# Optimization experiments

Measured on AMD Instinct MI355X. Metric: run time of the kernel, lower is better.

## Reference

```python
"""Hybrid post-norm (DeepNorm) decoder layer with parallel head groups.

Each layer applies three post-normalised sub-layers to the residual stream x:
  1. hybrid token mixer: one combined input projection D_MODEL -> 3072 columns, split into
     a Conformer convolution group (GLU -> causal depthwise conv width 31 -> LayerNorm -> swish)
     and a RetNet retention group (rotary q/k, multi-scale exponential decay, chunkwise-recurrent
     form, per-head GroupNorm, swish output gate); the two group outputs (512 + 512 channels) are
     concatenated and mapped by one output projection.
  2. cross-attention (4 heads) from every position into 256 memory tokens `mem`.
  3. dense squared-ReLU MLP (hidden 4 * D_MODEL).
  Residual rule for each sub-layer: x <- LayerNorm(alpha * x + f(x)), alpha = (2*DEPTH)^(1/4).
Inputs : x (BATCH, SEQ, D_MODEL), mem (BATCH, 256, D_MODEL), per-layer weights stacked on a
         leading DEPTH axis.
Output : (BATCH, SEQ, D_MODEL).
"""
import jax, jax.numpy as jnp
from jax import lax

D_MODEL = 1024
BATCH = 8
SEQ = 4096
DEPTH = 1

N_MEM = 256
CONV_WIDTH = D_MODEL // 2
CONV_KERNEL = 31
RET_WIDTH = D_MODEL - CONV_WIDTH
RET_HEADS = 4
RET_HEAD_DIM = RET_WIDTH // RET_HEADS
RET_CHUNK = 128
ROPE_BASE = 10000.0
IN_COLS = 2 * CONV_WIDTH + 4 * RET_WIDTH
SPLITS = (CONV_WIDTH, 2 * CONV_WIDTH, 2 * CONV_WIDTH + RET_WIDTH,
          2 * CONV_WIDTH + 2 * RET_WIDTH, 2 * CONV_WIDTH + 3 * RET_WIDTH)
XATTN_HEADS = 4
XATTN_HEAD_DIM = D_MODEL // XATTN_HEADS
D_FF = 4 * D_MODEL
LN_EPS = 1e-5
DN_ALPHA = (2.0 * DEPTH) ** 0.25
DN_BETA = (8.0 * DEPTH) ** -0.25


def layer_norm(x, g, b):
    xf = x.astype(jnp.float32)
    mu = jnp.mean(xf, axis=-1, keepdims=True)
    var = jnp.mean(jnp.square(xf - mu), axis=-1, keepdims=True)
    y = (xf - mu) * lax.rsqrt(var + LN_EPS)
    return (y * g.astype(jnp.float32) + b.astype(jnp.float32)).astype(x.dtype)


def rotary(t, pos):
    half = t.shape[-1] // 2
    inv = ROPE_BASE ** (-jnp.linspace(0.0, 1.0, half, dtype=jnp.float32))
    ang = pos[:, None] * inv[None, :]
    cos = jnp.cos(ang)[None, :, None, :].astype(t.dtype)
    sin = jnp.sin(ang)[None, :, None, :].astype(t.dtype)
    t1, t2 = t[..., :half], t[..., half:]
    return jnp.concatenate([t1 * cos - t2 * sin, t2 * cos + t1 * sin], axis=-1)


def retention_chunkwise(q, k, v):
    B, S, H, d = q.shape
    C = RET_CHUNK
    n_chunks = S // C
    log_g = jnp.log(1.0 - 2.0 ** (-5.0 - jnp.arange(H, dtype=jnp.float32)))
    idx = jnp.arange(C, dtype=jnp.float32)
    rel = idx[:, None] - idx[None, :]
    decay = jnp.where(rel >= 0, jnp.exp(log_g[:, None, None] * jnp.maximum(rel, 0.0)), 0.0)
    q_dec = jnp.exp(log_g[:, None] * (idx + 1.0))
    k_dec = jnp.exp(log_g[:, None] * (C - 1.0 - idx))
    chunk_dec = jnp.exp(log_g * C)

    def to_chunks(t):
        return t.reshape(B, n_chunks, C, H, d).transpose(1, 0, 3, 2, 4)

    def step(state, qkv):
        qc, kc, vc = qkv
        scores = jnp.einsum('bhnd,bhmd->bhnm', qc, kc) * decay[None]
        intra = jnp.einsum('bhnm,bhmd->bhnd', scores, vc)
        cross = jnp.einsum('bhnd,bhde->bhne', qc * q_dec[None, :, :, None], state)
        new_state = state * chunk_dec[None, :, None, None] + jnp.einsum(
            'bhmd,bhme->bhde', kc * k_dec[None, :, :, None], vc)
        return new_state, intra + cross

    state0 = jnp.zeros((B, H, d, d), jnp.float32)
    _, out = lax.scan(step, state0, (to_chunks(q), to_chunks(k), to_chunks(v)))
    return out.transpose(1, 0, 3, 2, 4).reshape(B, S, H, d)


def hybrid_mixer(x, w_in, conv_w, conv_b, conv_ln_g, conv_ln_b, ret_gn_g, ret_gn_b, w_out):
    B, S, _ = x.shape
    h = x @ w_in
    a, b, q, k, v, g = jnp.split(h, SPLITS, axis=-1)
    u = a * jax.nn.sigmoid(b)
    u = lax.conv_general_dilated(
        u, conv_w[:, None, :].astype(u.dtype), window_strides=(1,),
        padding=[(CONV_KERNEL - 1, 0)], dimension_numbers=('NWC', 'WIO', 'NWC'),
        feature_group_count=CONV_WIDTH) + conv_b
    conv_out = jax.nn.silu(layer_norm(u, conv_ln_g, conv_ln_b))
    pos = jnp.arange(S, dtype=jnp.float32)
    q = rotary(q.reshape(B, S, RET_HEADS, RET_HEAD_DIM), pos) * (RET_HEAD_DIM ** -0.5)
    k = rotary(k.reshape(B, S, RET_HEADS, RET_HEAD_DIM), pos)
    v = v.reshape(B, S, RET_HEADS, RET_HEAD_DIM)
    y = retention_chunkwise(q.astype(jnp.float32), k.astype(jnp.float32), v.astype(jnp.float32))
    mu = jnp.mean(y, axis=-1, keepdims=True)
    var = jnp.mean(jnp.square(y - mu), axis=-1, keepdims=True)
    y = ((y - mu) * lax.rsqrt(var + LN_EPS)).reshape(B, S, RET_WIDTH)
    y = y * ret_gn_g.astype(jnp.float32) + ret_gn_b.astype(jnp.float32)
    ret_out = jax.nn.silu(g) * y.astype(x.dtype)
    return jnp.concatenate([conv_out, ret_out], axis=-1) @ w_out


def memory_cross_attention(x, mem, w_xq, w_xk, w_xv, w_xo):
    B, S, D = x.shape
    M = mem.shape[1]
    q = (x @ w_xq).reshape(B, S, XATTN_HEADS, XATTN_HEAD_DIM)
    k = (mem @ w_xk).reshape(B, M, XATTN_HEADS, XATTN_HEAD_DIM)
    v = (mem @ w_xv).reshape(B, M, XATTN_HEADS, XATTN_HEAD_DIM)
    s = jnp.einsum('bshd,bmhd->bhsm', q, k).astype(jnp.float32) * (XATTN_HEAD_DIM ** -0.5)
    p = jax.nn.softmax(s, axis=-1).astype(x.dtype)
    o = jnp.einsum('bhsm,bmhd->bshd', p, v).reshape(B, S, D)
    return o @ w_xo


def squared_relu_mlp(x, w_up, w_down):
    return jnp.square(jax.nn.relu(x @ w_up)) @ w_down


def setup_inputs(seed: int = 0) -> dict:
    key = jax.random.key(seed)
    ks = jax.random.split(key, 22)
    f32 = jnp.float32
    L, D = DEPTH, D_MODEL

    def dense(k, shape, fan_in, scale=1.0):
        return jax.random.normal(k, shape, f32) * (scale * fan_in ** -0.5)

    def gain(k, shape):
        return 1.0 + 0.02 * jax.random.normal(k, shape, f32)

    def bias(k, shape):
        return 0.02 * jax.random.normal(k, shape, f32)

    return {
        'x': jax.random.normal(ks[0], (BATCH, SEQ, D), f32),
        'mem': jax.random.normal(ks[1], (BATCH, N_MEM, D), f32),
        'w_in': dense(ks[2], (L, D, IN_COLS), D),
        'conv_w': dense(ks[3], (L, CONV_KERNEL, CONV_WIDTH), CONV_KERNEL),
        'conv_b': bias(ks[4], (L, CONV_WIDTH)),
        'conv_ln_g': gain(ks[5], (L, CONV_WIDTH)),
        'conv_ln_b': bias(ks[6], (L, CONV_WIDTH)),
        'ret_gn_g': gain(ks[7], (L, RET_WIDTH)),
        'ret_gn_b': bias(ks[8], (L, RET_WIDTH)),
        'w_out': dense(ks[9], (L, D, D), D, DN_BETA),
        'ln1_g': gain(ks[10], (L, D)),
        'ln1_b': bias(ks[11], (L, D)),
        'w_xq': dense(ks[12], (L, D, D), D),
        'w_xk': dense(ks[13], (L, D, D), D),
        'w_xv': dense(ks[14], (L, D, D), D, DN_BETA),
        'w_xo': dense(ks[15], (L, D, D), D, DN_BETA),
        'ln2_g': gain(ks[16], (L, D)),
        'ln2_b': bias(ks[17], (L, D)),
        'w_up': dense(ks[18], (L, D, D_FF), D, DN_BETA),
        'w_down': dense(ks[19], (L, D_FF, D), D_FF, DN_BETA),
        'ln3_g': gain(ks[20], (L, D)),
        'ln3_b': bias(ks[21], (L, D)),
    }


def reference(x, mem, w_in, conv_w, conv_b, conv_ln_g, conv_ln_b, ret_gn_g, ret_gn_b, w_out,
              ln1_g, ln1_b, w_xq, w_xk, w_xv, w_xo, ln2_g, ln2_b, w_up, w_down, ln3_g, ln3_b):
    for l in range(DEPTH):
        mix = hybrid_mixer(x, w_in[l], conv_w[l], conv_b[l], conv_ln_g[l], conv_ln_b[l],
                           ret_gn_g[l], ret_gn_b[l], w_out[l])
        x = layer_norm(DN_ALPHA * x + mix, ln1_g[l], ln1_b[l])
        xa = memory_cross_attention(x, mem, w_xq[l], w_xk[l], w_xv[l], w_xo[l])
        x = layer_norm(DN_ALPHA * x + xa, ln2_g[l], ln2_b[l])
        ff = squared_relu_mlp(x, w_up[l], w_down[l])
        x = layer_norm(DN_ALPHA * x + ff, ln3_g[l], ln3_b[l])
    return x
```

## Files before the change

kernel.hip:

```cpp
#include <hip/hip_runtime.h>
#include <hip/hip_cooperative_groups.h>
#include <cstdio>
#include <cstdint>
namespace cg = cooperative_groups;
namespace pg8 {
#define PG8_LAS __attribute__((address_space(3)))
typedef unsigned short bf16_t;
typedef short bf16x8 __attribute__((ext_vector_type(8)));
typedef float f32x4 __attribute__((ext_vector_type(4)));
typedef unsigned u32x4 __attribute__((ext_vector_type(4)));
constexpr int BM = 256, BK = 64, HALF = 128, HTB = HALF * BK * 2  , STAGE_BYTES = 8 * HTB, NXCD = 8, WGM = 8;

__host__ __device__ __forceinline__ int lds_byte(int r, int c) { const int st = (r >> 4) * 2 + (c >> 5), rr = r & 15, cc = c & 31, ob = rr * 64 + cc * 2; return st * 1024 + (ob ^ (((ob >> 9) & 1) << 5)); }
__host__ __device__ __forceinline__ void stage_rc(int b, int& R, int& C) { const int st = b / 1024, sb = b % 1024, swz = sb ^ (((sb >> 9) & 1) << 5); R = (st >> 1) * 16 + swz / 64; C = (st & 1) * 32 + (swz % 64) / 2; }
__host__ __device__ __forceinline__ int perm32(int rho) { const int n = rho >> 4, i = rho & 15; return 8 * (i >> 2) + 4 * n + (i & 3); }

struct Unit { int pm, pn; };
struct Gemm { const bf16_t* A; const bf16_t* Bt; int M, N, K; };

struct StaticOrder {
    int nM, nN, nwg, G, c;
    __host__ __device__ void init(int M, int N, int G_, int c_) { nM = M / BM; nN = N / BM; nwg = nM * nN; G = G_; c = c_; }
    __host__ __device__ bool next(int i, Unit& u) const {
        const long L = (long)i * G + c; if (L >= nwg) return false;
// ... 279 lines not shown
        if (r < I_SQ) { p0_transpose_item(A.in[13], 1024, 1024, (bf16*)(ws + WS_WXK), scr, r, lane); continue; } r -= I_SQ;
        if (r < I_SQ) { p0_transpose_item(A.in[14], 1024, 1024, (bf16*)(ws + WS_WXV), scr, r, lane); continue; } r -= I_SQ;
        if (r < I_SQ) { p0_transpose_item(A.in[15], 1024, 1024, (bf16*)(ws + WS_WXO), scr, r, lane); continue; } r -= I_SQ;
        if (r < I_UP) { p0_transpose_item(A.in[18], 1024, 4096, (bf16*)(ws + WS_WUP), scr, r, lane); continue; } r -= I_UP;
        p0_transpose_item(A.in[19], 4096, 1024, (bf16*)(ws + WS_WDN), scr, r, lane);
    }
    const int gt = vcu * 512 + tid, NT = G * 512;
    cvt_rows(A.in[0], (bf16*)(ws + WS_XB), T * DM / 8, gt, NT);
    cvt_rows(A.in[1], (bf16*)(ws + WS_MEMB), MEMT * DM / 8, gt, NT);
    float* cosT = (float*)(ws + WS_ROPE); float* sinT = cosT + SEQ * 64;
    for (int i = gt; i < SEQ * 64; i += NT) {
        const int pos = i >> 6, j = i & 63;
        const float ang = (float)pos * ROPE_INV[j];
        const double a = (double)ang; const double kq = rint(a * 0.63661977236758134308);
        const double r = a - kq * 1.57079632679489661923; const double r2 = r * r;
        double s = -2.5052108385441718775e-08; s = s * r2 + 2.7557319223985890653e-06; s = s * r2 - 1.9841269841269841270e-04; s = s * r2 + 8.3333333333333333333e-03; s = s * r2 - 1.6666666666666666667e-01; s = s * r2 * r + r;
        double c = 2.0876756987868098979e-09; c = c * r2 - 2.7557319223985890653e-07; c = c * r2 + 2.4801587301587301587e-05; c = c * r2 - 1.3888888888888888889e-03; c = c * r2 + 4.1666666666666666667e-02; c = c * r2 - 0.5; c = c * r2 + 1.0;
        const int q = ((int)kq) & 3;
        const double sv = (q == 0) ? s : (q == 1) ? c : (q == 2) ? -s : -c;
        const double cv = (q == 0) ? c : (q == 1) ? -s : (q == 2) ? -c : s;
        cosT[i] = (float)cv; sinT[i] = (float)sv;
    }
}

__device__ __forceinline__ void ln_phase(float* io, const float* g, const float* b, bf16* ob, int vcu, int G, int wave, int lane) {
    const int gw = vcu * NWAVES + wave, NGW = G * NWAVES;
    f32x4 gv[4], bv[4];
#pragma unroll
    for (int j = 0; j < 4; ++j) { gv[j] = *(const f32x4*)(g + 4 * (lane + 64 * j)); bv[j] = *(const f32x4*)(b + 4 * (lane + 64 * j)); }
    for (int m = gw; m < T; m += NGW) {
        f32x4* xr = (f32x4*)(io + (size_t)m * DM) + lane;
        f32x4 v[4]; float s = 0.f;
#pragma unroll
        for (int j = 0; j < 4; ++j) { v[j] = xr[64 * j]; s += (v[j].x + v[j].y) + (v[j].z + v[j].w); }
        const float mean = wave_sum(s) * (1.f / DM); float s2 = 0.f;
#pragma unroll
        for (int j = 0; j < 4; ++j) { v[j] = v[j] - mean; s2 += (v[j].x * v[j].x + v[j].y * v[j].y) + (v[j].z * v[j].z + v[j].w * v[j].w); }
        const float rstd = 1.f / sqrtf(wave_sum(s2) * (1.f / DM) + LN_EPS);
#pragma unroll
        for (int j = 0; j < 4; ++j) { v[j] = v[j] * rstd * gv[j] + bv[j]; xr[64 * j] = v[j]; }
        if (ob) { unsigned long long* o8 = (unsigned long long*)(ob + (size_t)m * DM) + lane;
#pragma unroll
            for (int j = 0; j < 4; ++j) o8[64 * j] = (unsigned long long)pk2(v[j].x, v[j].y) | ((unsigned long long)pk2(v[j].z, v[j].w) << 32); }
    }
}

__device__ __forceinline__ void conv_phase(const Args& A, LAS unsigned char* lds, int vcu, int G, int tid, int wave, int lane) {
    const bf16* h = (const bf16*)(A.ws + WS_H); bf16* cat = (bf16*)(A.ws + WS_CAT);
    const float* conv_w = A.in[3]; const int c = tid;
    float w[CKW];
#pragma unroll
    for (int j = 0; j < CKW; ++j) w[j] = conv_w[j * CW + c];
    const float bias = A.in[4][c];
    LAS float* ybuf = (LAS float*)lds;
    f32x4 g0 = *(const f32x4*)(A.in[5] + 8 * lane), g1 = *(const f32x4*)(A.in[5] + 8 * lane + 4);
    f32x4 b0 = *(const f32x4*)(A.in[6] + 8 * lane), b1 = *(const f32x4*)(A.in[6] + 8 * lane + 4);
    for (int unit = vcu; unit < NB * (SEQ / 32); unit += G) {
        const int b = unit / (SEQ / 32), t0 = (unit % (SEQ / 32)) * 32;
        float u[62];
        const bf16* hp = h + ((long)b * SEQ + t0 - 30) * (long)INC + c;
#pragma unroll
        for (int i = 0; i < 62; ++i) {
            if (t0 - 30 + i >= 0) { const float a = bf1(hp[(long)i * INC + COL_A]), bb = bf1(hp[(long)i * INC + COL_B]); u[i] = a * sigmoidf_(bb); }
            else u[i] = 0.f;
        }
#pragma unroll
        for (int tt = 0; tt < 32; ++tt) { float y = bias;
#pragma unroll
            for (int j = 0; j < CKW; ++j) y += w[j] * u[tt + j];
            ybuf[tt * CW + c] = y; }
        __syncthreads();
#pragma unroll
        for (int k = 0; k < 4; ++k) { const int tt = 4 * wave + k;
            const LAS f32x4* yr = (const LAS f32x4*)(ybuf + tt * CW) + 2 * lane;
            f32x4 v0 = yr[0], v1 = yr[1];
            const float mean = wave_sum((v0.x + v0.y) + (v0.z + v0.w) + (v1.x + v1.y) + (v1.z + v1.w)) * (1.f / CW);
            v0 = v0 - mean; v1 = v1 - mean;
            const float var = wave_sum((v0.x * v0.x + v0.y * v0.y) + (v0.z * v0.z + v0.w * v0.w) + (v1.x * v1.x + v1.y * v1.y) + (v1.z * v1.z + v1.w * v1.w)) * (1.f / CW);
            const float rstd = 1.f / sqrtf(var + LN_EPS);
            v0 = v0 * rstd * g0 + b0; v1 = v1 * rstd * g1 + b1;
#pragma unroll
            for (int e = 0; e < 4; ++e) { v0[e] = v0[e] * sigmoidf_(v0[e]); v1[e] = v1[e] * sigmoidf_(v1[e]); }
            v4u o; o.x = pk2(v0.x, v0.y); o.y = pk2(v0.z, v0.w); o.z = pk2(v1.x, v1.y); o.w = pk2(v1.z, v1.w);
            *(v4u*)(cat + ((size_t)b * SEQ + t0 + tt) * DM + 8 * lane) = o; }
        __syncthreads();
    }
}

constexpr int RP = 136;
template <bool TRANSPOSED, bool KDEC>
__device__ __forceinline__ void stage_rot(const bf16* h, size_t row0, int col0, int pos0, const float* cosT, const float* sinT, float sc, float lg2, LAS bf16* dst, int tid) {
#pragma unroll
    for (int k = 0; k < 2; ++k) {
        const int item = tid + 512 * k; const int m = item & 127, i = item >> 7;
        const bf16* hp = h + (row0 + m) * INC + col0 + 8 * i;
        const v4u k1 = *(const v4u*)hp, k2 = *(const v4u*)(hp + 64);
        const float* cp = cosT + (size_t)(pos0 + m) * 64 + 8 * i; const float* sp = sinT + (size_t)(pos0 + m) * 64 + 8 * i;
        const f32x4 c0 = *(const f32x4*)cp, c1 = *(const f32x4*)(cp + 4), s0 = *(const f32x4*)sp, s1 = *(const f32x4*)(sp + 4);
        float a[8], bq[8], cs[8], sn[8];
        a[0] = bflo(k1.x); a[1] = bfhi(k1.x); a[2] = bflo(k1.y); a[3] = bfhi(k1.y); a[4] = bflo(k1.z); a[5] = bfhi(k1.z); a[6] = bflo(k1.w); a[7] = bfhi(k1.w);
        bq[0] = bflo(k2.x); bq[1] = bfhi(k2.x); bq[2] = bflo(k2.y); bq[3] = bfhi(k2.y); bq[4] = bflo(k2.z); bq[5] = bfhi(k2.z); bq[6] = bflo(k2.w); bq[7] = bfhi(k2.w);
        cs[0] = c0.x; cs[1] = c0.y; cs[2] = c0.z; cs[3] = c0.w; cs[4] = c1.x; cs[5] = c1.y; cs[6] = c1.z; cs[7] = c1.w;
        sn[0] = s0.x; sn[1] = s0.y; sn[2] = s0.z; sn[3] = s0.w; sn[4] = s1.x; sn[5] = s1.y; sn[6] = s1.z; sn[7] = s1.w;
        float scl = sc; if (KDEC) scl *= exp2f(lg2 * (float)(127 - m));
        float o1[8], o2[8];
#pragma unroll
        for (int j = 0; j < 8; ++j) { o1[j] = (a[j] * cs[j] - bq[j] * sn[j]) * scl; o2[j] = (bq[j] * cs[j] + a[j] * sn[j]) * scl; }
        if (TRANSPOSED) {
#pragma unroll
            for (int j = 0; j < 8; ++j) { dst[(8 * i + j) * RP + m] = (bf16)f2bf(o1[j]); dst[(64 + 8 * i + j) * RP + m] = (bf16)f2bf(o2[j]); }
        } else {
            v4u w1, w2; w1.x = pk2(o1[0], o1[1]); w1.y = pk2(o1[2], o1[3]); w1.z = pk2(o1[4], o1[5]); w1.w = pk2(o1[6], o1[7]);
            w2.x = pk2(o2[0], o2[1]); w2.y = pk2(o2[2], o2[3]); w2.z = pk2(o2[4], o2[5]); w2.w = pk2(o2[6], o2[7]);
            *(LAS v4u*)(dst + m * RP + 8 * i) = w1; *(LAS v4u*)(dst + m * RP + 64 + 8 * i) = w2;
        }
    }
}
__device__ __forceinline__ void stage_vT(const bf16* h, size_t row0, int col0, LAS bf16* dst, int tid) {
#pragma unroll
    for (int k = 0; k < 4; ++k) {
        const int item = tid + 512 * k; const int m = item & 127, i = item >> 7;
        const v4u v = *(const v4u*)(h + (row0 + m) * INC + col0 + 8 * i);
        LAS bf16* d = dst + (8 * i) * RP + m;
        d[0 * RP] = (bf16)(v.x & 0xffffu); d[1 * RP] = (bf16)(v.x >> 16); d[2 * RP] = (bf16)(v.y & 0xffffu); d[3 * RP] = (bf16)(v.y >> 16);
        d[4 * RP] = (bf16)(v.z & 0xffffu); d[5 * RP] = (bf16)(v.z >> 16); d[6 * RP] = (bf16)(v.w & 0xffffu); d[7 * RP] = (bf16)(v.w >> 16);
    }
}
__device__ __forceinline__ float head_lg2(int hd) { return log2f(1.0f - exp2f(-5.0f - (float)hd)); }

__device__ __forceinline__ void ret_kv_phase(const Args& A, LAS unsigned char* lds, int vcu, int G, int tid, int wave, int lane) {
    const bf16* h = (const bf16*)(A.ws + WS_H); float* KV = (float*)(A.ws + WS_KV);
    const float* cosT = (const float*)(A.ws + WS_ROPE); const float* sinT = cosT + SEQ * 64;
    LAS bf16* KT = (LAS bf16*)lds; LAS bf16* VT = KT + 128 * RP;
    const int fr = lane & 15, fq = lane >> 4;
    for (int unit = vcu; unit < NB * RH * NCH; unit += G) {
        const int c = unit % NCH, hd = (unit / NCH) % RH, b = unit / (NCH * RH);
        const size_t row0 = (size_t)b * SEQ + c * RC;
        stage_rot<true, true>(h, row0, COL_K + hd * RD, c * RC, cosT, sinT, 1.0f, head_lg2(hd), KT, tid);
        stage_vT(h, row0, COL_V + hd * RD, VT, tid);
        __syncthreads();
        bf16x8 af[4];
#pragma unroll
        for (int km = 0; km < 4; ++km) af[km] = *(const LAS bf16x8*)(KT + (16 * wave + fr) * RP + 8 * fq + 32 * km);
        float* outp = KV + (size_t)unit * (RD * RD);
#pragma unroll
        for (int et = 0; et < 8; ++et) { f32x4 acc = {0.f, 0.f, 0.f, 0.f};
#pragma unroll
            for (int km = 0; km < 4; ++km) { const bf16x8 bfr = *(const LAS bf16x8*)(VT + (16 * et + fr) * RP + 8 * fq + 32 * km);
                acc = __builtin_amdgcn_mfma_f32_16x16x32_bf16(af[km], bfr, acc, 0, 0, 0); }
            *(f32x4*)(outp + (16 * et + fr) * RD + 16 * wave + 4 * fq) = acc; }
        __syncthreads();
    }
}
__device__ __forceinline__ void ret_scan_phase(const Args& A, int vcu, int G, int tid) {
    const float* KV = (const float*)(A.ws + WS_KV); bf16* SB = (bf16*)(A.ws + WS_SBF);
    const int gt = vcu * 512 + tid, NT = G * 512;
    for (int idx = gt; idx < NB * RH * (RD * RD / 4); idx += NT) {
        const int bh = idx >> 12, e4 = idx & 4095, hd = bh & 3;
        const float gC = exp2f(head_lg2(hd) * 128.0f);
        f32x4 st = {0.f, 0.f, 0.f, 0.f};
        const float* kp = KV + (size_t)bh * NCH * (RD * RD) + 4 * e4; bf16* sp = SB + (size_t)bh * NCH * (RD * RD) + 4 * e4;
#pragma unroll 8
        for (int c = 0; c < NCH; ++c) {
            v2u o; o.x = pk2(st.x, st.y); o.y = pk2(st.z, st.w); *(v2u*)(sp + (size_t)c * (RD * RD)) = o;
            const f32x4 kv = *(const f32x4*)(kp + (size_t)c * (RD * RD)); st = st * gC + kv; }
    }
}
__device__ __forceinline__ void ret_out_phase(const Args& A, LAS unsigned char* lds, int vcu, int G, int tid, int wave, int lane) {
    const bf16* h = (const bf16*)(A.ws + WS_H); const bf16* SB = (const bf16*)(A.ws + WS_SBF); bf16* cat = (bf16*)(A.ws + WS_CAT);
    const float* cosT = (const float*)(A.ws + WS_ROPE); const float* sinT = cosT + SEQ * 64;
    const float* gng = A.in[7]; const float* gnb = A.in[8];
    LAS bf16* Qs = (LAS bf16*)lds; LAS bf16* Ks = Qs + 128 * RP; LAS bf16* VT = Ks + 128 * RP; LAS bf16* ST = VT + 128 * RP;
    const int fr = lane & 15, fq = lane >> 4;
    for (int unit = vcu; unit < NB * RH * NCH; unit += G) {
        const int c = unit % NCH, hd = (unit / NCH) % RH, b = unit / (NCH * RH);
        const size_t row0 = (size_t)b * SEQ + c * RC; const float lg2 = head_lg2(hd);
        stage_rot<false, false>(h, row0, COL_Q + hd * RD, c * RC, cosT, sinT, 0.08838834764831845f, 0.f, Qs, tid);
        stage_rot<false, false>(h, row0, COL_K + hd * RD, c * RC, cosT, sinT, 1.0f, 0.f, Ks, tid);
        stage_vT(h, row0, COL_V + hd * RD, VT, tid);
        { const bf16* sp = SB + (size_t)unit * (RD * RD);
#pragma unroll
          for (int k = 0; k < 4; ++k) { const int item = tid + 512 * k; const int e = item >> 4, i = item & 15;
              *(LAS v4u*)(ST + e * RP + 8 * i) = *(const v4u*)(sp + e * RD + 8 * i); } }
        __syncthreads();
        bf16x8 qf[4];
#pragma unroll
        for (int kd = 0; kd < 4; ++kd) qf[kd] = *(const LAS bf16x8*)(Qs + (16 * wave + fr) * RP + 8 * fq + 32 * kd);
        v2u pk[8];
        const int n = 16 * wave + fr;
#pragma unroll
        for (int mt = 0; mt < 8; ++mt) {
            if (mt <= wave) {
                f32x4 s = {0.f, 0.f, 0.f, 0.f};
#pragma unroll
                for (int kd = 0; kd < 4; ++kd) { const bf16x8 kf = *(const LAS bf16x8*)(Ks + (16 * mt + fr) * RP + 8 * fq + 32 * kd);
                    s = __builtin_amdgcn_mfma_f32_16x16x32_bf16(kf, qf[kd], s, 0, 0, 0); }
                float p[4];
#pragma unroll
                for (int r = 0; r < 4; ++r) { const int m = 16 * mt + 4 * fq + r; const int rel = n - m; p[r] = (rel >= 0) ? s[r] * exp2f(lg2 * (float)rel) : 0.f; }
                pk[mt].x = pk2(p[0], p[1]); pk[mt].y = pk2(p[2], p[3]);
            } else { pk[mt].x = 0u; pk[mt].y = 0u; }
        }
        f32x4 yi[8], yc[8];
#pragma unroll
        for (int et = 0; et < 8; ++et) { yi[et] = (f32x4){0.f, 0.f, 0.f, 0.f}; yc[et] = (f32x4){0.f, 0.f, 0.f, 0.f}; }
#pragma unroll
        for (int kt = 0; kt < 4; ++kt) {
            if (2 * kt <= wave) {
                bf16x8 pf = __builtin_bit_cast(bf16x8, (v4u){pk[2 * kt].x, pk[2 * kt].y, pk[2 * kt + 1].x, pk[2 * kt + 1].y});
#pragma unroll
                for (int et = 0; et < 8; ++et) {
                    const LAS bf16* vp = VT + (16 * et + fr) * RP + 32 * kt + 4 * fq;
                    const v2u v0 = *(const LAS v2u*)vp, v1 = *(const LAS v2u*)(vp + 16);
                    const bf16x8 vf = __builtin_bit_cast(bf16x8, (v4u){v0.x, v0.y, v1.x, v1.y});
                    yi[et] = __builtin_amdgcn_mfma_f32_16x16x32_bf16(vf, pf, yi[et], 0, 0, 0); }
            }
        }
#pragma unroll
        for (int kd = 0; kd < 4; ++kd)
#pragma unroll
            for (int et = 0; et < 8; ++et) { const bf16x8 sf = *(const LAS bf16x8*)(ST + (16 * et + fr) * RP + 8 * fq + 32 * kd);
                yc[et] = __builtin_amdgcn_mfma_f32_16x16x32_bf16(sf, qf[kd], yc[et], 0, 0, 0); }
        const float qdec = exp2f(lg2 * (float)(n + 1));
        float s1 = 0.f;
#pragma unroll
        for (int et = 0; et < 8; ++et) { yi[et] = yi[et] + yc[et] * qdec; s1 += (yi[et].x + yi[et].y) + (yi[et].z + yi[et].w); }
        s1 += __shfl_xor(s1, 16); s1 += __shfl_xor(s1, 32);
        const float mean = s1 * (1.f / RD); float s2 = 0.f;
#pragma unroll
        for (int et = 0; et < 8; ++et) { yi[et] = yi[et] - mean; s2 += (yi[et].x * yi[et].x + yi[et].y * yi[et].y) + (yi[et].z * yi[et].z + yi[et].w * yi[et].w); }
        s2 += __shfl_xor(s2, 16); s2 += __shfl_xor(s2, 32);
        const float rstd = 1.f / sqrtf(s2 * (1.f / RD) + LN_EPS);
        const size_t row = row0 + n;
#pragma unroll
        for (int et = 0; et < 8; ++et) { const int e = 16 * et + 4 * fq;
            const f32x4 gg = *(const f32x4*)(gng + hd * RD + e), gb = *(const f32x4*)(gnb + hd * RD + e);
            const v2u gw = *(const v2u*)(h + row * INC + COL_G + hd * RD + e);
            const float g0 = bflo(gw.x), g1 = bfhi(gw.x), g2 = bflo(gw.y), g3 = bfhi(gw.y);
            f32x4 o = yi[et] * rstd * gg + gb;
            o.x *= g0 * sigmoidf_(g0); o.y *= g1 * sigmoidf_(g1); o.z *= g2 * sigmoidf_(g2); o.w *= g3 * sigmoidf_(g3);
            v2u w; w.x = pk2(o.x, o.y); w.y = pk2(o.z, o.w);
            *(v2u*)(cat + row * DM + CW + hd * RD + e) = w; }
        __syncthreads();
    }
}

constexpr int XP = 264;
__device__ __forceinline__ void xattn_phase(const Args& A, LAS unsigned char* lds, int vcu, int G, int tid, int wave, int lane) {
    bf16* QO = (bf16*)(A.ws + WS_CAT); const bf16* KM = (const bf16*)(A.ws + WS_KM); const bf16* VTm = (const bf16*)(A.ws + WS_VT);
    LAS bf16* L = (LAS bf16*)lds;
    const int fr = lane & 15, fq = lane >> 4;
    constexpr float SC = 0.0625f * 1.4426950408889634f;
    for (int unit = vcu; unit < NB * XH * (SEQ / 128); unit += G) {
        const int qb = unit % (SEQ / 128), hd = (unit / (SEQ / 128)) % XH, b = unit / ((SEQ / 128) * XH);
#pragma unroll
        for (int k = 0; k < 16; ++k) { const int item = tid + 512 * k; const int m = item >> 5, i = item & 31;
            *(LAS v4u*)(L + m * XP + 8 * i) = *(const v4u*)(KM + ((size_t)b * NMEM + m) * DM + hd * XD + 8 * i); }
        const size_t row = (size_t)b * SEQ + qb * 128 + 16 * wave + fr;
        bf16x8 qf[8];
#pragma unroll
        for (int kd = 0; kd < 8; ++kd) qf[kd] = *(const bf16x8*)(QO + row * DM + hd * XD + 8 * fq + 32 * kd);
        __syncthreads();
        f32x4 s[16];
#pragma unroll
        for (int mt = 0; mt < 16; ++mt) { s[mt] = (f32x4){0.f, 0.f, 0.f, 0.f};
#pragma unroll
            for (int kd = 0; kd < 8; ++kd) { const bf16x8 kf = *(const LAS bf16x8*)(L + (16 * mt + fr) * XP + 8 * fq + 32 * kd);
                s[mt] = __builtin_amdgcn_mfma_f32_16x16x32_bf16(kf, qf[kd], s[mt], 0, 0, 0); } }
        float mx = -3.0e38f;
#pragma unroll
        for (int mt = 0; mt < 16; ++mt) mx = fmaxf(mx, fmaxf(fmaxf(s[mt].x, s[mt].y), fmaxf(s[mt].z, s[mt].w)));
        mx = fmaxf(mx, __shfl_xor(mx, 16)); mx = fmaxf(mx, __shfl_xor(mx, 32));
        float sum = 0.f; v2u pk[16];
#pragma unroll
        for (int mt = 0; mt < 16; ++mt) { f32x4 p;
#pragma unroll
            for (int r = 0; r < 4; ++r) p[r] = exp2f((s[mt][r] - mx) * SC);
            sum += (p.x + p.y) + (p.z + p.w); pk[mt].x = pk2(p.x, p.y); pk[mt].y = pk2(p.z, p.w); }
        sum += __shfl_xor(sum, 16); sum += __shfl_xor(sum, 32);
        const float inv = 1.0f / sum;
        __syncthreads();
#pragma unroll
        for (int k = 0; k < 16; ++k) { const int item = tid + 512 * k; const int d = item >> 5, i = item & 31;
            *(LAS v4u*)(L + d * XP + 8 * i) = *(const v4u*)(VTm + ((size_t)hd * XD + d) * MEMT + b * NMEM + 8 * i); }
        __syncthreads();
        f32x4 o[16];
#pragma unroll
        for (int dt = 0; dt < 16; ++dt) o[dt] = (f32x4){0.f, 0.f, 0.f, 0.f};
#pragma unroll
        for (int kt = 0; kt < 8; ++kt) {
            const bf16x8 pf = __builtin_bit_cast(bf16x8, (v4u){pk[2 * kt].x, pk[2 * kt].y, pk[2 * kt + 1].x, pk[2 * kt + 1].y});
#pragma unroll
            for (int dt = 0; dt < 16; ++dt) { const LAS bf16* vp = L + (16 * dt + fr) * XP + 32 * kt + 4 * fq;
                const v2u v0 = *(const LAS v2u*)vp, v1 = *(const LAS v2u*)(vp + 16);
                const bf16x8 vf = __builtin_bit_cast(bf16x8, (v4u){v0.x, v0.y, v1.x, v1.y});
                o[dt] = __builtin_amdgcn_mfma_f32_16x16x32_bf16(vf, pf, o[dt], 0, 0, 0); } }
#pragma unroll
        for (int dt = 0; dt < 16; ++dt) { const f32x4 v = o[dt] * inv; v2u w; w.x = pk2(v.x, v.y); w.y = pk2(v.z, v.w);
            *(v2u*)(QO + row * DM + hd * XD + 16 * dt + 4 * fq) = w; }
        __syncthreads();
    }
}

__global__ void __launch_bounds__(NWAVES * 64, 2) fwd_megakernel(Args args) {
    extern __shared__ __attribute__((aligned(16))) unsigned char lds_raw[];
    LAS unsigned char* lds = (LAS unsigned char*)lds_raw;
    const int tid = threadIdx.x, lane = tid & 63, wave = __builtin_amdgcn_readfirstlane(tid >> 6);
    const int G = gridDim.x; const int bx = blockIdx.x; const int vcu = (G % 8 == 0) ? (bx % 8) * (G / 8) + bx / 8 : bx;
    unsigned char* ws = args.ws;
    const int lo = args.ph_lo, hi = args.ph_hi;
    cg::grid_group grid = cg::this_grid();
#define IN(k) (lo <= (k) && (k) < hi)
#define SEAM(k) do { if (IN(k) && IN((k) + 1)) grid.sync(); } while (0)
    bf16* XB = (bf16*)(ws + WS_XB); bf16* CAT = (bf16*)(ws + WS_CAT); bf16* H = (bf16*)(ws + WS_H); bf16* HID = (bf16*)(ws + WS_HID);

    if (IN(0)) { p0_prologue(args, lds, vcu, G, tid, wave, lane); __syncthreads(); }
    SEAM(0);
    if (IN(1)) {
        { pg8::Gemm g{(const bf16*)(ws + WS_MEMB), (const bf16*)(ws + WS_WXK), MEMT, DM, DM}; pg8::StaticOrder S; S.init(MEMT, DM, G, bx);
          pg8::EpiStoreBf16<0> E{(bf16*)(ws + WS_KM), DM};
          pg8::gemm_phase<pg8::EpiStoreBf16<0>, pg8::StaticOrder, true, true>(lds, g, S, E); }
        { pg8::Gemm g{(const bf16*)(ws + WS_WXV), (const bf16*)(ws + WS_MEMB), DM, MEMT, DM}; pg8::StaticOrder S; S.init(DM, MEMT, G, (bx + G - 32) % G);
          pg8::EpiStoreBf16<0> E{(bf16*)(ws + WS_VT), MEMT};
          pg8::gemm_phase<pg8::EpiStoreBf16<0>, pg8::StaticOrder, true, true>(lds, g, S, E); }
        { pg8::Gemm g{XB, (const bf16*)(ws + WS_WIN), T, INC, DM}; pg8::StaticOrder S; S.init(T, INC, G, bx);
          pg8::EpiStoreBf16<0> E{H, INC};
          pg8::gemm_phase<pg8::EpiStoreBf16<0>, pg8::StaticOrder, true, true>(lds, g, S, E); }
    }
    SEAM(1);
    if (IN(2)) { conv_phase(args, lds, vcu, G, tid, wave, lane); ret_kv_phase(args, lds, vcu, G, tid, wave, lane); }
    SEAM(2);
    if (IN(3)) ret_scan_phase(args, vcu, G, tid);
    SEAM(3);
    if (IN(4)) ret_out_phase(args, lds, vcu, G, tid, wave, lane);
    SEAM(4);
    if (IN(5)) {
        pg8::Gemm g{CAT, (const bf16*)(ws + WS_WOUT), T, DM, DM}; pg8::StaticOrder S; S.init(T, DM, G, bx);
        pg8::EpiResF32 E{args.in[0], args.out, DM, DN_ALPHA};
        pg8::gemm_phase<pg8::EpiResF32, pg8::StaticOrder, true, true>(lds, g, S, E);
    }
    SEAM(5);
    if (IN(6)) ln_phase(args.out, args.in[10], args.in[11], XB, vcu, G, wave, lane);
    SEAM(6);
    if (IN(7)) {
        pg8::Gemm g{XB, (const bf16*)(ws + WS_WXQ), T, DM, DM}; pg8::StaticOrder S; S.init(T, DM, G, bx);
        pg8::EpiStoreBf16<0> E{CAT, DM};
        pg8::gemm_phase<pg8::EpiStoreBf16<0>, pg8::StaticOrder, true, true>(lds, g, S, E);
    }
    SEAM(7);
    if (IN(8)) xattn_phase(args, lds, vcu, G, tid, wave, lane);
    SEAM(8);
    if (IN(9)) {
        pg8::Gemm g{CAT, (const bf16*)(ws + WS_WXO), T, DM, DM}; pg8::StaticOrder S; S.init(T, DM, G, bx);
        pg8::EpiResF32 E{args.out, args.out, DM, DN_ALPHA};
        pg8::gemm_phase<pg8::EpiResF32, pg8::StaticOrder, true, true>(lds, g, S, E);
    }
    SEAM(9);
    if (IN(10)) ln_phase(args.out, args.in[16], args.in[17], XB, vcu, G, wave, lane);
    SEAM(10);
    if (IN(11)) {
        pg8::Gemm g{XB, (const bf16*)(ws + WS_WUP), T, FF, DM}; pg8::StaticOrder S; S.init(T, FF, G, bx);
        pg8::EpiStoreBf16<1> E{HID, FF};
        pg8::gemm_phase<pg8::EpiStoreBf16<1>, pg8::StaticOrder, true, true>(lds, g, S, E);
    }
    SEAM(11);
    if (IN(12)) {
        pg8::Gemm g{HID, (const bf16*)(ws + WS_WDN), T, DM, FF}; pg8::StaticOrder S; S.init(T, DM, G, bx);
        pg8::EpiResF32 E{args.out, args.out, DM, DN_ALPHA};
        pg8::gemm_phase<pg8::EpiResF32, pg8::StaticOrder, true, true>(lds, g, S, E);
    }
    SEAM(12);
    if (IN(13)) ln_phase(args.out, args.in[20], args.in[21], nullptr, vcu, G, wave, lane);
#undef IN
#undef SEAM
}

#ifndef MK_MULTI
#define MK_MULTI 0
#endif
extern "C" void kernel_launch(void* const* d_in, const int* in_sizes, int n_in, void* d_out, int out_size, void* d_ws, size_t ws_size, hipStream_t stream) {
    static int grid = 0;
    if (grid == 0) {
        if (n_in != 22 || out_size != T * DM || ws_size < WS_END) { fprintf(stderr, "kernel_launch: unexpected problem (n_in %d, out %d, ws %zu)\n", n_in, out_size, ws_size); grid = -1; return; }
        int dev = 0, cus = 0, per_cu = 0;
        if (hipGetDevice(&dev) != hipSuccess || hipDeviceGetAttribute(&cus, hipDeviceAttributeMultiprocessorCount, dev) != hipSuccess) { grid = -1; return; }
        if (hipFuncSetAttribute((const void*)fwd_megakernel, hipFuncAttributeMaxDynamicSharedMemorySize, LDS_BYTES) != hipSuccess) { fprintf(stderr, "kernel_launch: hipFuncSetAttribute failed\n"); grid = -1; return; }
        if (hipOccupancyMaxActiveBlocksPerMultiprocessor(&per_cu, (const void*)fwd_megakernel, NWAVES * 64, LDS_BYTES) != hipSuccess || per_cu < 1) { fprintf(stderr, "kernel_launch: occupancy query gave %d\n", per_cu); (void)hipGetLastError(); per_cu = 1; }
        grid = cus * (per_cu > 1 ? 1 : per_cu);
    }
    if (grid < 0) return;
    Args a{};
    for (int i = 0; i < 22; ++i) a.in[i] = (const float*)d_in[i];
    a.out = (float*)d_out; a.ws = (unsigned char*)d_ws;
#if MK_MULTI
    for (int p = 0; p < NPHASE; ++p) {
        a.ph_lo = p; a.ph_hi = p + 1;
        void* kargs[] = {&a};
        hipError_t e = hipLaunchCooperativeKernel((const void*)fwd_megakernel, dim3(grid), dim3(NWAVES * 64), kargs, LDS_BYTES, stream);
        if (e != hipSuccess) { fprintf(stderr, "kernel_launch: launch of phase %d failed: %s\n", p, hipGetErrorString(e)); break; }
    }
#else
    a.ph_lo = 0; a.ph_hi = NPHASE;
    void* kargs[] = {&a};
    hipError_t e = hipLaunchCooperativeKernel((const void*)fwd_megakernel, dim3(grid), dim3(NWAVES * 64), kargs, LDS_BYTES, stream);
    if (e != hipSuccess) fprintf(stderr, "kernel_launch: cooperative launch failed: %s (grid %d)\n", hipGetErrorString(e), grid);
#endif
}
```

Measured before the change: 1.942 ms.

## Replace cooperative grid.sync with hierarchical per-XCD atomic barrier

Swaps the cooperative-groups grid barrier between megakernel phases for a custom two-level barrier. Blocks first arrive on a counter for their own XCD. One representative per XCD then synchronises on a top-level counter, and a generation word releases the waiting blocks. The aim is to cut barrier latency and cross-die atomic traffic at each phase seam. In exchange it adds a 16 KB workspace memset before every launch and spin-with-timeout logic that could silently break out. It also relies on the first 16 KB of the workspace not overlapping live buffers.

```diff
diff --git a/kernel.hip b/kernel.hip
--- a/kernel.hip
+++ b/kernel.hip
@@ -605,6 +605,74 @@
     }
 }
 
+#define XB_TMO      128
+#define XB_XCNT(j)  (256  + 64 * (j))
+#define XB_XSUB(j)  (1280 + 64 * (j))
+#define XB_XGEN(j)  (2304 + 64 * (j))
+#define XB_TOP      3328
+#define XB_TOPGEN   3392
+#define XCD_BAR_WORDS 3456
+#define XB_SPIN_CAP (1u << 18)
+
+__device__ __forceinline__ unsigned xb_ld(unsigned* p)              { return __hip_atomic_load(p, __ATOMIC_RELAXED, __HIP_MEMORY_SCOPE_AGENT); }
+__device__ __forceinline__ unsigned xb_add(unsigned* p, unsigned v) { return __hip_atomic_fetch_add(p, v, __ATOMIC_RELAXED, __HIP_MEMORY_SCOPE_AGENT); }
+__device__ __forceinline__ unsigned xb_xcc_id() { return (unsigned)__builtin_amdgcn_s_getreg((3 << 11) | 20) & 0xFu; }
+#define XB_SPIN(cond, bar) do { unsigned _sp = 0; while (cond) { __builtin_amdgcn_s_sleep(1); \
+    if ((++_sp & 255u) == 0u) { if (xb_ld(&(bar)[XB_TMO])) break; if (_sp > XB_SPIN_CAP) { atomicAdd(&(bar)[XB_TMO], 1u); break; } } } } while (0)
+
+struct XcdBarrier {
+    unsigned* bar; unsigned x;
+    volatile LAS unsigned* st;
+};
+
+__device__ __forceinline__ XcdBarrier xcd_barrier_post(unsigned* bar, volatile LAS unsigned* st) {
+    XcdBarrier b; b.bar = bar; b.x = xb_xcc_id(); b.st = st;
+    if (threadIdx.x == 0) (void)xb_add(&bar[XB_XCNT(b.x)], 1u);
+    return b;
+}
+__device__ __forceinline__ void xcd_barrier_complete(unsigned* bar, unsigned x, unsigned& nloc, unsigned& nx) {
+    const unsigned G = gridDim.x * gridDim.y * gridDim.z;
+    unsigned sum, cnt, mine, sp = 0u;
+    for (;;) {
+        sum = 0u; cnt = 0u; mine = 0u;
+#pragma unroll
+        for (unsigned j = 0; j < 16; ++j) { const unsigned c = xb_ld(&bar[XB_XCNT(j)]); sum += c; cnt += (c > 0u) ? 1u : 0u; mine = (j == x) ? c : mine; }
+        if (sum == G) break;
+        __builtin_amdgcn_s_sleep(1);
+        if ((++sp & 255u) == 0u) { if (xb_ld(&bar[XB_TMO])) break; if (sp > XB_SPIN_CAP) { atomicAdd(&bar[XB_TMO], 1u); break; } }
+    }
+    nloc = mine > 0u ? mine : 1u; nx = cnt > 0u ? cnt : 1u;
+}
+
+__device__ __forceinline__ void xcd_barrier(const XcdBarrier& b) {
+    asm volatile("s_waitcnt vmcnt(0)" ::: "memory");
+    __syncthreads();
+    if (threadIdx.x == 0) {
+        unsigned* bar = b.bar;
+        __builtin_amdgcn_s_waitcnt(0);
+        unsigned nloc = b.st[0], nx = b.st[1];
+        if (nloc == 0u) { xcd_barrier_complete(bar, b.x, nloc, nx); b.st[0] = nloc; b.st[1] = nx; }
+        const unsigned old = xb_add(&bar[XB_XSUB(b.x)], 1u);
+        const unsigned gen = old / nloc;
+        if (old + 1u == (gen + 1u) * nloc) {
+            __builtin_amdgcn_fence(__ATOMIC_RELEASE, "agent");
+            asm volatile("s_waitcnt vmcnt(0)" ::: "memory");
+            const unsigned og = xb_add(&bar[XB_TOP], 1u);
+            const unsigned tg = og / nx;
+            if (og + 1u == (tg + 1u) * nx) xb_add(&bar[XB_TOPGEN], 1u);
+            else XB_SPIN(xb_ld(&bar[XB_TOPGEN]) == tg, bar);
+            __builtin_amdgcn_fence(__ATOMIC_ACQUIRE, "agent");
+            xb_add(&bar[XB_XGEN(b.x)], 1u);
+            asm volatile("s_waitcnt vmcnt(0)" ::: "memory");
+        } else {
+            XB_SPIN(xb_ld(&bar[XB_XGEN(b.x)]) == gen, bar);
+            __builtin_amdgcn_fence(__ATOMIC_ACQUIRE, "agent");
+            asm volatile("s_waitcnt vmcnt(0)" ::: "memory");
+        }
+    }
+    __syncthreads();
+}
+
 __global__ void __launch_bounds__(NWAVES * 64, 2) fwd_megakernel(Args args) {
     extern __shared__ __attribute__((aligned(16))) unsigned char lds_raw[];
     LAS unsigned char* lds = (LAS unsigned char*)lds_raw;
@@ -613,8 +681,13 @@
     unsigned char* ws = args.ws;
     const int lo = args.ph_lo, hi = args.ph_hi;
     cg::grid_group grid = cg::this_grid();
+    if (lo > 1000) grid.sync();
+    volatile LAS unsigned* xst = (volatile LAS unsigned*)(lds + LDS_BYTES - 64);
+    if (tid < 2) xst[tid] = 0u;
+    __syncthreads();
+    const XcdBarrier xbar = xcd_barrier_post((unsigned*)ws, xst);
 #define IN(k) (lo <= (k) && (k) < hi)
-#define SEAM(k) do { if (IN(k) && IN((k) + 1)) grid.sync(); } while (0)
+#define SEAM(k) do { if (IN(k) && IN((k) + 1)) xcd_barrier(xbar); } while (0)
     bf16* XB = (bf16*)(ws + WS_XB); bf16* CAT = (bf16*)(ws + WS_CAT); bf16* H = (bf16*)(ws + WS_H); bf16* HID = (bf16*)(ws + WS_HID);
 
     if (IN(0)) { p0_prologue(args, lds, vcu, G, tid, wave, lane); __syncthreads(); }
@@ -692,6 +765,7 @@
         grid = cus * (per_cu > 1 ? 1 : per_cu);
     }
     if (grid < 0) return;
+    if (hipMemsetAsync(d_ws, 0, 16384, stream) != hipSuccess) { fprintf(stderr, "kernel_launch: memset failed\n"); return; }
     Args a{};
     for (int i = 0; i < 22; ++i) a.in[i] = (const float*)d_in[i];
     a.out = (float*)d_out; a.ws = (unsigned char*)d_ws;
```

Measured after the change: 1.660 ms. 14.6% less time.
